# Kernel optimization log

Measured on AMD Instinct MI355X. Metric: run time of the kernel, lower is better.

The kernel has to match this reference:

```python
"""Hybrid parallel-branch decoder block (1 layer).

Residual stream x: (BATCH, SEQ, D_MODEL) float32; positions: (BATCH, SEQ) int32.
Layer:  h = RMSNorm(x)
        z = h @ W_in  -> [pool channels | q | k | v | gate_pool | gate_attn]
        a = multi-scale causal pooling mixer (4 groups, windows 2/4/8/16, pool - x,
            per-group linear map, per-channel scale)            -> D_MODEL wide
        b = sliding-window GQA (window 128, QK-norm, partial rotary, learned sinks)
                                                                -> D_MODEL wide
        x = x + W_out (sigmoid(gate_pool) * a + sigmoid(gate_attn) * b)
        x = x + ConvGLU-FFN(RMSNorm(x))   (up-proj -> causal depthwise conv w=3 -> SiLU gate -> down)
Output: (BATCH, SEQ, D_MODEL).
"""
import jax, jax.numpy as jnp
from jax import lax

D_MODEL = 1024
BATCH = 8
SEQ = 4096
DEPTH = 1

POOL_WINDOWS = (2, 4, 8, 16)
N_POOL_GROUPS = len(POOL_WINDOWS)
POOL_WIDTH = D_MODEL
POOL_GROUP = POOL_WIDTH // N_POOL_GROUPS
HEAD_DIM = 64
N_Q_HEADS = D_MODEL // HEAD_DIM
N_KV_HEADS = 2
GQA_GROUP = N_Q_HEADS // N_KV_HEADS
WINDOW = 128
BLOCK = 128
ROPE_DIM = HEAD_DIM // 4
ROPE_THETA = 500000.0
Q_WIDTH = N_Q_HEADS * HEAD_DIM
KV_WIDTH = N_KV_HEADS * HEAD_DIM
D_FF = 2816
CONV_WIDTH = 3
EPS = 1e-6
IN_WIDTH = POOL_WIDTH + Q_WIDTH + 2 * KV_WIDTH + 2 * D_MODEL


def rmsnorm(x, g):
    xf = x.astype(jnp.float32)
    r = lax.rsqrt(jnp.mean(xf * xf, axis=-1, keepdims=True) + EPS)
    return (xf * r * g.astype(jnp.float32)).astype(x.dtype)


def partial_rope(x, positions):
    half = ROPE_DIM // 2
    inv_freq = ROPE_THETA ** (-jnp.arange(0, ROPE_DIM, 2, dtype=jnp.float32) / ROPE_DIM)
    ang = positions.astype(jnp.float32)[..., None] * inv_freq
    cos = jnp.cos(ang)[:, :, None, :]
    sin = jnp.sin(ang)[:, :, None, :]
    xf = x.astype(jnp.float32)
    x1, x2, xp = xf[..., :half], xf[..., half:ROPE_DIM], xf[..., ROPE_DIM:]
    out = jnp.concatenate([x1 * cos - x2 * sin, x2 * cos + x1 * sin, xp], axis=-1)
    return out.astype(x.dtype)


def pool_mixer(u, w_pool, pool_scale):
    B, S, _ = u.shape
    ug = u.reshape(B, S, N_POOL_GROUPS, POOL_GROUP).astype(jnp.float32)
    cs = jnp.cumsum(ug, axis=1)
    t = jnp.arange(S, dtype=jnp.float32)
    pooled = []
    for g, w in enumerate(POOL_WINDOWS):
        csg = cs[:, :, g]
        shifted = jnp.pad(csg, ((0, 0), (w, 0), (0, 0)))[:, :S]
        count = jnp.minimum(t + 1.0, float(w))[None, :, None]
        pooled.append((csg - shifted) / count)
    pooled = jnp.stack(pooled, axis=2) - ug
    mixed = jnp.einsum('bsgc,gcd->bsgd', pooled.astype(u.dtype), w_pool)
    return mixed.reshape(B, S, POOL_WIDTH) * pool_scale


def swa_sink_attention(q, k, v, sinks):
    B, S = q.shape[0], q.shape[1]
    nb = S // BLOCK
    qb = q.reshape(B, nb, BLOCK, N_KV_HEADS, GQA_GROUP, HEAD_DIM)

    def band(t):
        tb = t.reshape(B, nb, BLOCK, N_KV_HEADS, HEAD_DIM)
        prev = jnp.pad(tb, ((0, 0), (1, 0), (0, 0), (0, 0), (0, 0)))[:, :-1]
        return jnp.concatenate([prev, tb], axis=2)

    kb, vb = band(k), band(v)
    s = jnp.einsum('bnqhgd,bnkhd->bhgnqk', qb, kb,
                   preferred_element_type=jnp.float32)
    q_pos = jnp.arange(BLOCK)[:, None] + BLOCK
    k_pos = jnp.arange(2 * BLOCK)[None, :]
    rel_ok = (k_pos <= q_pos) & (q_pos - k_pos < WINDOW)
    blk_ok = (jnp.arange(nb)[:, None, None] > 0) | (k_pos[None] >= BLOCK)
    mask = rel_ok[None] & blk_ok
    s = jnp.where(mask, s, -jnp.inf)
    sink = sinks.astype(jnp.float32).reshape(1, N_KV_HEADS, GQA_GROUP, 1, 1, 1)
    m = jnp.maximum(jnp.max(s, axis=-1, keepdims=True), sink)
    p = jnp.exp(s - m)
    denom = jnp.sum(p, axis=-1, keepdims=True) + jnp.exp(sink - m)
    probs = (p / denom).astype(v.dtype)
    out = jnp.einsum('bhgnqk,bnkhd->bnqhgd', probs, vb)
    return out.reshape(B, S, Q_WIDTH)


def causal_depthwise_conv(u, w, b):
    S = u.shape[1]
    up = jnp.pad(u, ((0, 0), (CONV_WIDTH - 1, 0), (0, 0)))
    y = b
    for j in range(CONV_WIDTH):
        y = y + w[j] * up[:, j:j + S]
    return y


def setup_inputs(seed: int = 0) -> dict:
    key = jax.random.key(seed)
    ks = jax.random.split(key, 18)
    f32 = jnp.float32
    nrm = lambda k, shape, s: jax.random.normal(k, shape, f32) * s
    x = jax.random.normal(ks[0], (BATCH, SEQ, D_MODEL), f32)
    offsets = jax.random.randint(ks[1], (BATCH, 1), 0, 1024, dtype=jnp.int32)
    positions = offsets + jnp.arange(SEQ, dtype=jnp.int32)[None, :]
    return {
        "x": x,
        "positions": positions,
        "attn_norm": 1.0 + nrm(ks[2], (DEPTH, D_MODEL), 0.05),
        "w_in": nrm(ks[3], (DEPTH, D_MODEL, IN_WIDTH), D_MODEL ** -0.5),
        "b_gate": nrm(ks[4], (DEPTH, 2 * D_MODEL), 0.1),
        "w_pool": nrm(ks[5], (DEPTH, N_POOL_GROUPS, POOL_GROUP, POOL_GROUP), POOL_GROUP ** -0.5),
        "pool_scale": 1.0 + nrm(ks[6], (DEPTH, POOL_WIDTH), 0.1),
        "q_norm": 1.0 + nrm(ks[7], (DEPTH, HEAD_DIM), 0.05),
        "k_norm": 1.0 + nrm(ks[8], (DEPTH, HEAD_DIM), 0.05),
        "sinks": nrm(ks[9], (DEPTH, N_Q_HEADS), 0.5),
        "w_out": nrm(ks[10], (DEPTH, D_MODEL, D_MODEL), D_MODEL ** -0.5),
        "ffn_norm": 1.0 + nrm(ks[11], (DEPTH, D_MODEL), 0.05),
        "w_up": nrm(ks[12], (DEPTH, D_MODEL, 2 * D_FF), D_MODEL ** -0.5),
        "conv_w": nrm(ks[13], (DEPTH, CONV_WIDTH, 2 * D_FF), CONV_WIDTH ** -0.5),
        "conv_b": nrm(ks[14], (DEPTH, 2 * D_FF), 0.02),
        "w_down": nrm(ks[15], (DEPTH, D_FF, D_MODEL), D_FF ** -0.5),
    }


def reference(x, positions, attn_norm, w_in, b_gate, w_pool, pool_scale, q_norm, k_norm,
              sinks, w_out, ffn_norm, w_up, conv_w, conv_b, w_down):
    B, S, _ = x.shape
    scale = HEAD_DIM ** -0.5
    for l in range(DEPTH):
        h = rmsnorm(x, attn_norm[l])
        z = h @ w_in[l]
        o1 = POOL_WIDTH
        o2 = o1 + Q_WIDTH
        o3 = o2 + KV_WIDTH
        o4 = o3 + KV_WIDTH
        u_pool = z[..., :o1]
        q = z[..., o1:o2].reshape(B, S, N_Q_HEADS, HEAD_DIM)
        k = z[..., o2:o3].reshape(B, S, N_KV_HEADS, HEAD_DIM)
        v = z[..., o3:o4].reshape(B, S, N_KV_HEADS, HEAD_DIM)
        gates = jax.nn.sigmoid((z[..., o4:] + b_gate[l]).astype(jnp.float32)).astype(x.dtype)
        g_pool, g_attn = gates[..., :D_MODEL], gates[..., D_MODEL:]

        a = pool_mixer(u_pool, w_pool[l], pool_scale[l])

        q = partial_rope(rmsnorm(q, q_norm[l]), positions) * scale
        k = partial_rope(rmsnorm(k, k_norm[l]), positions)
        b = swa_sink_attention(q, k, v, sinks[l])

        x = x + (g_pool * a + g_attn * b) @ w_out[l]

        h = rmsnorm(x, ffn_norm[l])
        up = causal_depthwise_conv(h @ w_up[l], conv_w[l], conv_b[l])
        gate, val = up[..., :D_FF], up[..., D_FF:]
        x = x + (jax.nn.silu(gate) * val) @ w_down[l]
    return x
```

## Files before the change

kernel.hip:

```cpp
#include <hip/hip_runtime.h>
#include <cstdio>
#include <cstdint>
#include <cmath>

#ifndef MK_N_LAUNCHES
#define MK_N_LAUNCHES 1
#endif

constexpr int DM = 1024, NBATCH = 8, SEQ = 4096, M = NBATCH * SEQ;
constexpr int NIN = 4352, DFF = 2816, NUP = 2 * DFF;
constexpr int ZQ = 1024, ZK = 2048, ZV = 2176, ZG = 2304;
constexpr float EPS = 1e-6f, LOG2E = 1.4426950408889634f;

#define GAS __attribute__((address_space(1)))
#define LAS __attribute__((address_space(3)))
typedef unsigned short bf16_t;
typedef unsigned v4u __attribute__((ext_vector_type(4)));
typedef float f32x4 __attribute__((ext_vector_type(4)));
typedef short bf16x8 __attribute__((ext_vector_type(8)));
typedef GAS unsigned gu32;
#define RLX_AGENT __ATOMIC_RELAXED, __HIP_MEMORY_SCOPE_AGENT
#define LDS_WAIT() asm volatile("s_waitcnt lgkmcnt(0)" ::: "memory")
#define VM_WAIT() asm volatile("s_waitcnt vmcnt(0)" ::: "memory")

// ... 94 lines not shown
        if (!has_next) break;
#pragma unroll
        for (int a = 0; a < 2; ++a)
#pragma unroll
            for (int b = 0; b < 2; ++b)
#pragma unroll
                for (int m = 0; m < 4; ++m)
#pragma unroll
                    for (int n = 0; n < 2; ++n) acc[a][b][m][n] = (f32x4){0.f, 0.f, 0.f, 0.f};
        cur = nxt; cA = nA; cB = nB; ++ui;
        if constexpr (ALIGN_EPI) { if (wr == 1) PG8_BAR; }
    }
    PG8_WAIT_V(0);
    if constexpr (!ALIGN_EPI) { if (wr == 0) PG8_BAR; }
    PG8_BAR;
#undef PG8_SA
#undef PG8_SB
#undef PG8_STAGE
#undef PG8_LDA
#undef PG8_LDB
#undef PG8_MMA
#undef PG8_WAIT_V
#undef PG8_WAIT_L
#undef PG8_BAR
#undef PG8_SCHED
}

struct EpiIn {
    static constexpr int BMODE = 2, AMODE = 0;
    const float* r1; const float* qn; const float* kn; const float* bg; bf16_t* U; bf16_t* Q; bf16_t* Kb; bf16_t* Vb; bf16_t* G;
    __device__ __forceinline__ void operator()(const f32x4 (&acc)[2][2][4][2], const Unit& u, int wr, int wc, int fr, int fq) const {
        const int row0 = u.pm * BM + wr * 64 + fr, hc = wc * 64 + 8 * fq, pn = u.pn;
        int mode, ld, coloff; bf16_t* base; const float* par = nullptr; float qs = 1.f;
        if (pn < 4) { mode = 0; base = U; ld = DM; coloff = pn * 256 + hc; }
        else if (pn < 8) { mode = 1; base = Q; ld = DM; coloff = (pn - 4) * 256 + hc; par = qn + 8 * fq; qs = 0.125f * LOG2E; }
        else if (pn == 8) { if (wc < 2) { mode = 1; base = Kb; ld = 128; coloff = hc; par = kn + 8 * fq; } else { mode = 0; base = Vb; ld = 128; coloff = hc - 128; } }
        else { mode = 2; base = G; ld = 2 * DM; coloff = (pn - 9) * 256 + hc; par = bg + coloff; }
        float rs[8];
#pragma unroll
        for (int e = 0; e < 8; ++e) rs[e] = r1[row0 + (e >> 2) * HALF + (e & 3) * 16];
        f32x4 pv[2][2];
#pragma unroll
        for (int bj = 0; bj < 2; ++bj)
#pragma unroll
            for (int n = 0; n < 2; ++n) pv[bj][n] = par ? *(const f32x4*)(par + 32 * bj + 4 * n) : (f32x4){0.f, 0.f, 0.f, 0.f};
        asm volatile("" : "+v"(rs[0]), "+v"(rs[1]), "+v"(rs[2]), "+v"(rs[3]), "+v"(rs[4]), "+v"(rs[5]), "+v"(rs[6]), "+v"(rs[7]));
        asm volatile("" : "+v"(pv[0][0]), "+v"(pv[0][1]), "+v"(pv[1][0]), "+v"(pv[1][1]));
#pragma unroll
        for (int e = 0; e < 8; ++e) { const int ai = e >> 2, m = e & 3; const int row = row0 + ai * HALF + m * 16;
            f32x4 v[2][2];
#pragma unroll
            for (int bj = 0; bj < 2; ++bj)
#pragma unroll
                for (int n = 0; n < 2; ++n) v[bj][n] = acc[ai][bj][m][n] * rs[e];
            if (mode == 1) { float ss = 0.f;
#pragma unroll
                for (int bj = 0; bj < 2; ++bj)
#pragma unroll
                    for (int n = 0; n < 2; ++n) ss += (v[bj][n][0] * v[bj][n][0] + v[bj][n][1] * v[bj][n][1]) + (v[bj][n][2] * v[bj][n][2] + v[bj][n][3] * v[bj][n][3]);
                ss += __shfl_xor(ss, 16); ss += __shfl_xor(ss, 32);
                const float rr = qs / sqrtf(ss * (1.f / 64.f) + EPS);
#pragma unroll
                for (int bj = 0; bj < 2; ++bj)
#pragma unroll
                    for (int n = 0; n < 2; ++n) v[bj][n] = v[bj][n] * rr * pv[bj][n]; }
            else if (mode == 2) {
#pragma unroll
                for (int bj = 0; bj < 2; ++bj)
#pragma unroll
                    for (int n = 0; n < 2; ++n)
#pragma unroll
                        for (int j = 0; j < 4; ++j) v[bj][n][j] = sigmoidf_(v[bj][n][j] + pv[bj][n][j]); }
            bf16_t* rowp = base + (size_t)row * ld + coloff;
#pragma unroll
            for (int bj = 0; bj < 2; ++bj) { v4u w; w.x = pk2(v[bj][0][0], v[bj][0][1]); w.y = pk2(v[bj][0][2], v[bj][0][3]); w.z = pk2(v[bj][1][0], v[bj][1][1]); w.w = pk2(v[bj][1][2], v[bj][1][3]);
                *(v4u*)(rowp + 32 * bj) = w; } }
    }
};
struct EpiRes {
    static constexpr int BMODE = 0, AMODE = 0;
    const float* base; float* out; int ldc;
    __device__ __forceinline__ void operator()(const f32x4 (&acc)[2][2][4][2], const Unit& u, int wr, int wc, int fr, int fq) const {
        const int row0 = u.pm * BM + wr * 64 + fr, col0 = u.pn * BM + wc * 32 + 4 * fq;
#pragma unroll
        for (int ai = 0; ai < 2; ++ai) { f32x4 b[4][2][2];
#pragma unroll
            for (int m = 0; m < 4; ++m)
#pragma unroll
                for (int bj = 0; bj < 2; ++bj)
#pragma unroll
                    for (int n = 0; n < 2; ++n) b[m][bj][n] = *(const f32x4*)(base + (size_t)(row0 + ai * HALF + m * 16) * ldc + col0 + bj * HALF + n * 16);
#pragma unroll
            for (int m = 0; m < 4; ++m) asm volatile("" : "+v"(b[m][0][0]), "+v"(b[m][0][1]), "+v"(b[m][1][0]), "+v"(b[m][1][1]));
#pragma unroll
            for (int m = 0; m < 4; ++m)
#pragma unroll
                for (int bj = 0; bj < 2; ++bj)
#pragma unroll
                    for (int n = 0; n < 2; ++n) *(f32x4*)(out + (size_t)(row0 + ai * HALF + m * 16) * ldc + col0 + bj * HALF + n * 16) = b[m][bj][n] + acc[ai][bj][m][n];
            asm volatile("" ::: "memory"); }
    }
};
struct EpiMix {
    static constexpr int BMODE = 1, AMODE = 0;
    const bf16_t* G; const bf16_t* BO; bf16_t* MIX;
    __device__ __forceinline__ void operator()(const f32x4 (&acc)[2][2][4][2], const Unit& u, int wr, int wc, int fr, int fq) const {
        const int row0 = u.pm * BM + wr * 64 + fr, col0 = u.pn * BM + wc * 32 + 8 * fq;
#pragma unroll
        for (int ai = 0; ai < 2; ++ai)
#pragma unroll
            for (int mh = 0; mh < 2; ++mh) { v4u gp[2][2], ga[2][2], bo[2][2];
#pragma unroll
                for (int mm = 0; mm < 2; ++mm)
#pragma unroll
                    for (int bj = 0; bj < 2; ++bj) { const size_t row = (size_t)(row0 + ai * HALF + (2 * mh + mm) * 16); const int c = col0 + bj * HALF;
                        gp[mm][bj] = *(const v4u*)(G + row * (2 * DM) + c); ga[mm][bj] = *(const v4u*)(G + row * (2 * DM) + DM + c); bo[mm][bj] = *(const v4u*)(BO + row * DM + c); }
                asm volatile("" : "+v"(gp[0][0]), "+v"(gp[0][1]), "+v"(gp[1][0]), "+v"(gp[1][1]), "+v"(ga[0][0]), "+v"(ga[0][1]), "+v"(ga[1][0]), "+v"(ga[1][1]));
                asm volatile("" : "+v"(bo[0][0]), "+v"(bo[0][1]), "+v"(bo[1][0]), "+v"(bo[1][1]));
#pragma unroll
                for (int mm = 0; mm < 2; ++mm)
#pragma unroll
                    for (int bj = 0; bj < 2; ++bj) { const int m = 2 * mh + mm; const size_t row = (size_t)(row0 + ai * HALF + m * 16); const int c = col0 + bj * HALF;
                        float p[8], a[8], b[8], o[8]; unpack8(gp[mm][bj], p); unpack8(ga[mm][bj], a); unpack8(bo[mm][bj], b);
                        const f32x4 a0 = acc[ai][bj][m][0], a1 = acc[ai][bj][m][1];
#pragma unroll
                        for (int j = 0; j < 4; ++j) { o[j] = p[j] * a0[j] + a[j] * b[j]; o[4 + j] = p[4 + j] * a1[j] + a[4 + j] * b[4 + j]; }
                        *(v4u*)(MIX + row * DM + c) = pack8(o); }
                asm volatile("" ::: "memory"); }
    }
};
struct EpiOut1 {
    static constexpr int BMODE = 1, AMODE = 0;
    const float* x; float* out; bf16_t* X1B; float* SSQ;
    __device__ __forceinline__ void operator()(const f32x4 (&acc)[2][2][4][2], const Unit& u, int wr, int wc, int fr, int fq) const {
        const int row0 = u.pm * BM + wr * 64 + fr, col0 = u.pn * BM + wc * 32 + 8 * fq;
#pragma unroll
        for (int ai = 0; ai < 2; ++ai) { f32x4 xv[4][2][2];
#pragma unroll
            for (int m = 0; m < 4; ++m)
#pragma unroll
                for (int bj = 0; bj < 2; ++bj) { const size_t off = (size_t)(row0 + ai * HALF + m * 16) * DM + col0 + bj * HALF; xv[m][bj][0] = *(const f32x4*)(x + off); xv[m][bj][1] = *(const f32x4*)(x + off + 4); }
#pragma unroll
            for (int m = 0; m < 4; ++m) asm volatile("" : "+v"(xv[m][0][0]), "+v"(xv[m][0][1]), "+v"(xv[m][1][0]), "+v"(xv[m][1][1]));
#pragma unroll
            for (int m = 0; m < 4; ++m) { const size_t row = (size_t)(row0 + ai * HALF + m * 16); float ss = 0.f;
#pragma unroll
                for (int bj = 0; bj < 2; ++bj) { const size_t off = row * DM + col0 + bj * HALF;
                    const f32x4 v0 = xv[m][bj][0] + acc[ai][bj][m][0], v1 = xv[m][bj][1] + acc[ai][bj][m][1];
                    *(f32x4*)(out + off) = v0; *(f32x4*)(out + off + 4) = v1;
                    ss += (v0[0] * v0[0] + v0[1] * v0[1]) + (v0[2] * v0[2] + v0[3] * v0[3]) + (v1[0] * v1[0] + v1[1] * v1[1]) + (v1[2] * v1[2] + v1[3] * v1[3]);
                    v4u w; w.x = pk2(v0[0], v0[1]); w.y = pk2(v0[2], v0[3]); w.z = pk2(v1[0], v1[1]); w.w = pk2(v1[2], v1[3]);
                    *(v4u*)(X1B + off) = w; }
                ss += __shfl_xor(ss, 16); ss += __shfl_xor(ss, 32);
                if (fq == 0) SSQ[row * 16 + u.pn * 4 + wc] = ss; }
            asm volatile("" ::: "memory"); }
    }
};
__device__ __forceinline__ float dpp_shr1(float v) { return __int_as_float(__builtin_amdgcn_update_dpp(0, __float_as_int(v), 0x111, 0xf, 0xf, true)); }
__device__ __forceinline__ f32x4 dpp_shr1(f32x4 v) { f32x4 r; r[0] = dpp_shr1(v[0]); r[1] = dpp_shr1(v[1]); r[2] = dpp_shr1(v[2]); r[3] = dpp_shr1(v[3]); return r; }
struct EpiConv {
    static constexpr int BMODE = 1, AMODE = 1;
    const float* ssq; const float* cw; const float* cb; bf16_t* HACT; float* Y01; float* HALO;
    __device__ __forceinline__ void operator()(f32x4 (&acc)[2][2][4][2], const Unit& u, int wr, int wc, int fr, int fq) const {
#define AE(e, bj, n) acc[(e) >> 2][bj][(e) & 3][n]
        const int trow0 = u.pm * BM + 128 * wr + 8 * fr, q = u.pm * 2 + wr, colg = u.pn * 128 + wc * 32 + 8 * fq;
        f32x4 sp[8], cwv[4][4];
#pragma unroll
        for (int e = 0; e < 8; ++e) sp[e] = *(const f32x4*)(ssq + (size_t)(trow0 + e) * 16 + 4 * fq);
#define LDCW(it) do { const int c = ((it) >> 1) * DFF + colg + 4 * ((it) & 1); cwv[it][0] = *(const f32x4*)(cw + c); cwv[it][1] = *(const f32x4*)(cw + NUP + c); cwv[it][2] = *(const f32x4*)(cw + 2 * NUP + c); cwv[it][3] = *(const f32x4*)(cb + c); } while (0)
        LDCW(0);
        asm volatile("" : "+v"(sp[0]), "+v"(sp[1]), "+v"(sp[2]), "+v"(sp[3]), "+v"(sp[4]), "+v"(sp[5]), "+v"(sp[6]), "+v"(sp[7]));
#pragma unroll
        for (int e = 0; e < 8; ++e) { float t = (sp[e].x + sp[e].y) + (sp[e].z + sp[e].w); t += __shfl_xor(t, 16); t += __shfl_xor(t, 32);
            const float r2 = 1.f / sqrtf(t * (1.f / 1024.f) + EPS);
#pragma unroll
            for (int bj = 0; bj < 2; ++bj) { AE(e, bj, 0) *= r2; AE(e, bj, 1) *= r2; }
            asm volatile("" : "+v"(AE(e, 0, 0)), "+v"(AE(e, 0, 1)), "+v"(AE(e, 1, 0)), "+v"(AE(e, 1, 1))); }
        if (fr == 15) {
#pragma unroll
            for (int e = 6; e < 8; ++e)
#pragma unroll
                for (int bj = 0; bj < 2; ++bj) { float* hp = HALO + ((size_t)(q * 2 + (e - 6)) * NUP + bj * DFF + colg); *(f32x4*)hp = AE(e, bj, 0); *(f32x4*)(hp + 4) = AE(e, bj, 1); } }
#pragma unroll
        for (int it = 0; it < 4; ++it) { const int bj = it >> 1, n = it & 1;
            asm volatile("" ::: "memory");
            if (it < 3) LDCW(it + 1);
            asm volatile("" : "+v"(cwv[it][0]), "+v"(cwv[it][1]), "+v"(cwv[it][2]), "+v"(cwv[it][3]));
            const f32x4 w0 = cwv[it][0], w1 = cwv[it][1], w2 = cwv[it][2], bb = cwv[it][3];
            const f32x4 p6 = dpp_shr1(AE(6, bj, n)), p7 = dpp_shr1(AE(7, bj, n));
#pragma unroll
            for (int e = 7; e >= 2; --e) AE(e, bj, n) = w2 * AE(e, bj, n) + (w1 * AE(e - 1, bj, n) + (w0 * AE(e - 2, bj, n) + bb));
            AE(1, bj, n) = w2 * AE(1, bj, n) + (w1 * AE(0, bj, n) + (w0 * p7 + bb));
            AE(0, bj, n) = w2 * AE(0, bj, n) + (w1 * p7 + (w0 * p6 + bb));
            asm volatile("" : "+v"(AE(0, bj, n)), "+v"(AE(1, bj, n)), "+v"(AE(2, bj, n)), "+v"(AE(3, bj, n)), "+v"(AE(4, bj, n)), "+v"(AE(5, bj, n)), "+v"(AE(6, bj, n)), "+v"(AE(7, bj, n))); }
#undef LDCW
        if (fr == 0) {
#pragma unroll
            for (int e = 0; e < 2; ++e)
#pragma unroll
                for (int bj = 0; bj < 2; ++bj) { float* yp = Y01 + ((size_t)(q * 2 + e) * NUP + bj * DFF + colg); *(f32x4*)yp = AE(e, bj, 0); *(f32x4*)(yp + 4) = AE(e, bj, 1); } }
#pragma unroll
        for (int e = 0; e < 8; ++e) { const f32x4 g0 = AE(e, 0, 0), g1 = AE(e, 0, 1), v0 = AE(e, 1, 0), v1 = AE(e, 1, 1); float o[8];
#pragma unroll
            for (int j = 0; j < 4; ++j) { o[j] = g0[j] * sigmoidf_(g0[j]) * v0[j]; o[4 + j] = g1[j] * sigmoidf_(g1[j]) * v1[j]; }
            *(v4u*)(HACT + (size_t)(trow0 + e) * DFF + colg) = pack8(o); asm volatile("" ::: "memory"); }
#undef AE
    }
};
}

constexpr int NWAVES = 8, NTHR = NWAVES * 64;
constexpr int N_PHASES = 13;
constexpr size_t MiB = 1u << 20;
constexpr size_t WS_CTL = 0, CTL_ZERO_BYTES = 1 * MiB;
constexpr size_t WS_R1 = 1 * MiB;
constexpr size_t WS_SSQ = 498 * MiB;
constexpr size_t WS_TAB = 2 * MiB;
constexpr size_t WS_WIN = 4 * MiB, WS_WP = 13 * MiB, WS_WO = 14 * MiB, WS_WU = 16 * MiB, WS_WD = 28 * MiB;
constexpr size_t WS_XB = 34 * MiB;
constexpr size_t WS_Z = 98 * MiB;
constexpr size_t WS_Y01 = WS_Z, WS_HALO = WS_Z + 16 * MiB, WS_HACT = WS_Z + 176 * MiB;
constexpr size_t WS_B = 370 * MiB;
constexpr size_t WS_AP = 434 * MiB;
constexpr size_t WS_END = 500 * MiB;
static_assert(WS_WIN + (size_t)NIN * DM * 2 <= WS_WP && WS_WU + (size_t)NUP * DM * 2 <= WS_WD && WS_WD + (size_t)DM * DFF * 2 <= WS_XB, "weights map");
static_assert(WS_Z + (size_t)M * NIN * 2 <= WS_B && WS_HACT + (size_t)M * DFF * 2 <= WS_SSQ && WS_AP + (size_t)M * DM * 2 <= WS_SSQ, "activation map");
constexpr int CW_BAR = 4096;
constexpr int RING_BYTES = 131072, LDSCTL_OFF = RING_BYTES, MISC_OFF = LDSCTL_OFF + 320, LDS_BYTES = 147456;

#define XB_TMO      128
#define XB_XCNT(j)  (256  + 64 * (j))
#define XB_XSUB(j)  (1280 + 64 * (j))
#define XB_XGEN(j)  (2304 + 64 * (j))
#define XB_TOP      3328
#define XB_TOPGEN   3392
#define XCD_BAR_WORDS 3456
#define XB_SPIN_CAP (1u << 18)
__device__ __forceinline__ unsigned xb_ld(unsigned* p)              { return __hip_atomic_load(p, __ATOMIC_RELAXED, __HIP_MEMORY_SCOPE_AGENT); }
__device__ __forceinline__ unsigned xb_add(unsigned* p, unsigned v) { return __hip_atomic_fetch_add(p, v, __ATOMIC_RELAXED, __HIP_MEMORY_SCOPE_AGENT); }
__device__ __forceinline__ unsigned xb_xcc_id() { return (unsigned)__builtin_amdgcn_s_getreg((3 << 11) | 20) & 0xFu; }
#define XB_SPIN(cond, bar) do { unsigned _sp = 0; while (cond) { __builtin_amdgcn_s_sleep(1); \
    if ((++_sp & 255u) == 0u) { if (xb_ld(&(bar)[XB_TMO])) break; if (_sp > XB_SPIN_CAP) { atomicAdd(&(bar)[XB_TMO], 1u); break; } } } } while (0)
struct XcdBarrier { unsigned* bar; unsigned x; volatile LAS unsigned* st; };
__device__ __forceinline__ XcdBarrier xcd_barrier_post(unsigned* bar, volatile LAS unsigned* st) {
    XcdBarrier b; b.bar = bar; b.x = xb_xcc_id(); b.st = st;
    if (threadIdx.x == 0) (void)xb_add(&bar[XB_XCNT(b.x)], 1u);
    return b;
}
__device__ __forceinline__ void xcd_barrier_complete(unsigned* bar, unsigned x, unsigned& nloc, unsigned& nx) {
    const unsigned G = gridDim.x * gridDim.y * gridDim.z;
    unsigned sum, cnt, mine, sp = 0u;
    for (;;) {
        sum = 0u; cnt = 0u; mine = 0u;
#pragma unroll
        for (unsigned j = 0; j < 16; ++j) { const unsigned c = xb_ld(&bar[XB_XCNT(j)]); sum += c; cnt += (c > 0u) ? 1u : 0u; mine = (j == x) ? c : mine; }
        if (sum == G) break;
        __builtin_amdgcn_s_sleep(1);
        if ((++sp & 255u) == 0u) { if (xb_ld(&bar[XB_TMO])) break; if (sp > XB_SPIN_CAP) { atomicAdd(&bar[XB_TMO], 1u); break; } }
    }
    nloc = mine > 0u ? mine : 1u; nx = cnt > 0u ? cnt : 1u;
}
__device__ __forceinline__ void xcd_barrier(const XcdBarrier& b) {
    asm volatile("s_waitcnt vmcnt(0)" ::: "memory");
    __syncthreads();
    if (threadIdx.x == 0) {
        unsigned* bar = b.bar;
        __builtin_amdgcn_s_waitcnt(0);
        unsigned nloc = b.st[0], nx = b.st[1];
        if (nloc == 0u) { xcd_barrier_complete(bar, b.x, nloc, nx); b.st[0] = nloc; b.st[1] = nx; }
        const unsigned old = xb_add(&bar[XB_XSUB(b.x)], 1u);
        const unsigned gen = old / nloc;
        if (old + 1u == (gen + 1u) * nloc) {
            __builtin_amdgcn_fence(__ATOMIC_RELEASE, "agent");
            asm volatile("s_waitcnt vmcnt(0)" ::: "memory");
            const unsigned og = xb_add(&bar[XB_TOP], 1u);
            const unsigned tg = og / nx;
            if (og + 1u == (tg + 1u) * nx) xb_add(&bar[XB_TOPGEN], 1u);
            else XB_SPIN(xb_ld(&bar[XB_TOPGEN]) == tg, bar);
            __builtin_amdgcn_fence(__ATOMIC_ACQUIRE, "agent");
            xb_add(&bar[XB_XGEN(b.x)], 1u);
            asm volatile("s_waitcnt vmcnt(0)" ::: "memory");
        } else {
            XB_SPIN(xb_ld(&bar[XB_XGEN(b.x)]) == gen, bar);
            __builtin_amdgcn_fence(__ATOMIC_ACQUIRE, "agent");
            asm volatile("s_waitcnt vmcnt(0)" ::: "memory");
        }
    }
    __syncthreads();
}

struct Frame {
    LAS unsigned char* lds; volatile LAS unsigned* MISC; gu32* ctl;
    int tid, lane, wave, vcu, G;
};
__device__ __forceinline__ float wave_sum(float v) {
#pragma unroll
    for (int o = 1; o < 64; o <<= 1) v += __shfl_xor(v, o);
    return v;
}

__device__ __forceinline__ void p0_transpose_item(const float* W, int K, int N, bf16_t* WT, const float* kscale, const float* nscale, LAS float* scr, int item, int lane) {
    const int nblk = N / 32, kb = item / nblk, nb = item % nblk, k0 = 64 * kb, n0 = 32 * nb;
    const float ns = nscale ? nscale[n0 + (lane & 31)] : 1.f;
#pragma unroll 8
    for (int i = 0; i < 32; ++i) { const int kk = 2 * i + (lane >> 5); const float ks = kscale ? kscale[k0 + kk] : 1.f; scr[kk * 33 + (lane & 31)] = W[(size_t)(k0 + kk) * N + n0 + (lane & 31)] * ks * ns; }
    LDS_WAIT(); asm volatile("" ::: "memory");
    const int c = lane & 7;
#pragma unroll
    for (int j = 0; j < 4; ++j) { const int n = (lane >> 3) + 8 * j; const LAS float* s = scr + (8 * c) * 33 + n;
        v4u o; o.x = pk2(s[0 * 33], s[1 * 33]); o.y = pk2(s[2 * 33], s[3 * 33]); o.z = pk2(s[4 * 33], s[5 * 33]); o.w = pk2(s[6 * 33], s[7 * 33]);
        *(GAS v4u*)(WT + (size_t)(n0 + n) * K + k0 + 8 * c) = o; }
    LDS_WAIT(); asm volatile("" ::: "memory");
}
__device__ __forceinline__ void row_bf16_rs(int lane, const float* xrow, bf16_t* orow, float* rs) {
    const GAS f32x4* xr = (const GAS f32x4*)xrow + lane;
    f32x4 v[4]; float s = 0.f;
#pragma unroll
    for (int j = 0; j < 4; ++j) { v[j] = xr[64 * j]; s += (v[j].x * v[j].x + v[j].y * v[j].y) + (v[j].z * v[j].z + v[j].w * v[j].w); }
    s = wave_sum(s);
    if (lane == 0) *rs = 1.f / sqrtf(s * (1.f / DM) + EPS);
    GAS unsigned long long* o8 = (GAS unsigned long long*)orow + lane;
#pragma unroll
    for (int j = 0; j < 4; ++j) o8[64 * j] = (unsigned long long)pk2(v[j].x, v[j].y) | ((unsigned long long)pk2(v[j].z, v[j].w) << 32);
}

typedef float f32x16 __attribute__((ext_vector_type(16)));
typedef short s16x4 __attribute__((ext_vector_type(4)));
constexpr int AT_KP = 72, AT_VP = 260;
constexpr int AT_K_OFF = 0, AT_V_OFF = 256 * AT_KP * 2, AT_W_OFF = 71680, AT_W_BYTES = 4608;
static_assert(AT_V_OFF + 64 * AT_VP * 2 <= AT_W_OFF && AT_W_OFF + 8 * AT_W_BYTES <= RING_BYTES, "attention LDS map");
__device__ __forceinline__ int crow16(int r, int hi) { return (r & 3) + 8 * (r >> 2) + 4 * hi; }
__device__ __forceinline__ void attn_phase(Frame& F, const bf16_t* Q, int ldq, const bf16_t* K, int ldk, const bf16_t* V, int ldv, const float* TAB, const float* sinks, bf16_t* BO) {
    LAS bf16_t* Ks = (LAS bf16_t*)(F.lds + AT_K_OFF); LAS bf16_t* Vt = (LAS bf16_t*)(F.lds + AT_V_OFF);
    LAS bf16_t* stg = (LAS bf16_t*)(F.lds + AT_W_OFF + F.wave * AT_W_BYTES); LAS float* wsf = (LAS float*)(F.lds + AT_W_OFF + F.wave * AT_W_BYTES + 4096);
    const int lane = F.lane, r32 = lane & 31, hi = lane >> 5;
    const float NEG = -INFINITY;
    for (int unit = F.vcu; unit < NBATCH * 32 * 2; unit += F.G) {
        const int kvh = unit & 1, nblk = (unit >> 1) & 31, b = unit >> 6;
        const long row0 = (long)b * SEQ + (long)nblk * 128;
        __syncthreads();
#pragma unroll
        for (int i = 0; i < 4; ++i) { const int c = F.tid + i * NTHR, r = c >> 3, ch = c & 7; const long grow = row0 - 128 + r; v4u kv = {0u, 0u, 0u, 0u}, vv = {0u, 0u, 0u, 0u};
            const bool live = grow >= (long)b * SEQ;
            if (live) { kv = *(const v4u*)(K + (size_t)grow * ldk + 64 * kvh + 8 * ch); vv = *(const v4u*)(V + (size_t)grow * ldv + 64 * kvh + 8 * ch); }
            {
                v4u pr; pr.x = __shfl_xor(kv.x, 1); pr.y = __shfl_xor(kv.y, 1); pr.z = __shfl_xor(kv.z, 1); pr.w = __shfl_xor(kv.w, 1);
                if (live && ch < 2) { float a[8], p[8], o[8]; unpack8(kv, a); unpack8(pr, p);
                    const float* tb = TAB + (size_t)grow * 16; const f32x4 c0 = *(const f32x4*)tb, c1 = *(const f32x4*)(tb + 4), s0 = *(const f32x4*)(tb + 8), s1 = *(const f32x4*)(tb + 12);
                    const float sg = ch == 0 ? -1.f : 1.f;
#pragma unroll
                    for (int j = 0; j < 4; ++j) { o[j] = a[j] * c0[j] + sg * p[j] * s0[j]; o[4 + j] = a[4 + j] * c1[j] + sg * p[4 + j] * s1[j]; }
                    kv = pack8(o); } }
            *(LAS v4u*)(Ks + r * AT_KP + 8 * ch) = kv;
            LAS bf16_t* vp = Vt + (8 * ch) * AT_VP + r;
            vp[0 * AT_VP] = (bf16_t)(vv.x & 0xffffu); vp[1 * AT_VP] = (bf16_t)(vv.x >> 16); vp[2 * AT_VP] = (bf16_t)(vv.y & 0xffffu); vp[3 * AT_VP] = (bf16_t)(vv.y >> 16);
            vp[4 * AT_VP] = (bf16_t)(vv.z & 0xffffu); vp[5 * AT_VP] = (bf16_t)(vv.z >> 16); vp[6 * AT_VP] = (bf16_t)(vv.w & 0xffffu); vp[7 * AT_VP] = (bf16_t)(vv.w >> 16); }
        __syncthreads();
        const int head = kvh * 8 + F.wave;
        const float sinkv = sinks[head] * LOG2E;
#pragma unroll 1
        for (int c = 0; c < 4; ++c) {
            const bf16_t* qp = Q + (size_t)(row0 + 32 * c + r32) * ldq + 64 * head + 8 * hi;
            bf16x8 qf[4];
#pragma unroll
            for (int s = 0; s < 4; ++s) qf[s] = *(const bf16x8*)(qp + 16 * s);
            {
                const float* tb = TAB + (size_t)(row0 + 32 * c + r32) * 16; const f32x4 c0 = *(const f32x4*)tb, c1 = *(const f32x4*)(tb + 4), s0 = *(const f32x4*)(tb + 8), s1 = *(const f32x4*)(tb + 12);
                const v4u w = __builtin_bit_cast(v4u, qf[0]); v4u pr; pr.x = __shfl_xor(w.x, 32); pr.y = __shfl_xor(w.y, 32); pr.z = __shfl_xor(w.z, 32); pr.w = __shfl_xor(w.w, 32);
                float a[8], p[8], o[8]; unpack8(w, a); unpack8(pr, p); const float sg = hi == 0 ? -1.f : 1.f;
#pragma unroll
                for (int j = 0; j < 4; ++j) { o[j] = a[j] * c0[j] + sg * p[j] * s0[j]; o[4 + j] = a[4 + j] * c1[j] + sg * p[4 + j] * s1[j]; }
                qf[0] = __builtin_bit_cast(bf16x8, pack8(o)); }
            f32x16 S[5];
#pragma unroll
            for (int t = 0; t < 5; ++t) {
#pragma unroll
                for (int r = 0; r < 16; ++r) S[t][r] = 0.f;
                const LAS bf16_t* kp = Ks + ((c + t) * 32 + r32) * AT_KP + 8 * hi;
#pragma unroll
                for (int s = 0; s < 4; ++s) { const bf16x8 kf = *(const LAS bf16x8*)(kp + 16 * s); S[t] = __builtin_amdgcn_mfma_f32_32x32x16_bf16(kf, qf[s], S[t], 0, 0, 0); }
            }
#pragma unroll
            for (int r = 0; r < 16; ++r) { const int jj = crow16(r, hi); if (!(jj > r32)) S[0][r] = NEG; if (!(jj <= r32)) S[4][r] = NEG; }
#pragma unroll
            for (int t = 0; t < 5; ++t) { if (nblk == 0 && c + t < 4) {
#pragma unroll
                for (int r = 0; r < 16; ++r) S[t][r] = NEG; } }
            float mx = NEG;
#pragma unroll
            for (int t = 0; t < 5; ++t)
#pragma unroll
                for (int r = 0; r < 16; ++r) mx = fmaxf(mx, S[t][r]);
            mx = fmaxf(mx, __shfl_xor(mx, 32)); mx = fmaxf(mx, sinkv);
            float l = 0.f;
#pragma unroll
            for (int t = 0; t < 5; ++t)
#pragma unroll
                for (int r = 0; r < 16; ++r) { const float p = __builtin_amdgcn_exp2f(S[t][r] - mx); S[t][r] = p; l += p; }
            l += __shfl_xor(l, 32); l += __builtin_amdgcn_exp2f(sinkv - mx);
            f32x16 O[2];
#pragma unroll
            for (int r = 0; r < 16; ++r) { O[0][r] = 0.f; O[1][r] = 0.f; }
#pragma unroll
            for (int t = 0; t < 5; ++t)
#pragma unroll
                for (int s = 0; s < 2; ++s) {
                    v4u pw; pw.x = pk2(S[t][8 * s + 0], S[t][8 * s + 1]); pw.y = pk2(S[t][8 * s + 2], S[t][8 * s + 3]); pw.z = pk2(S[t][8 * s + 4], S[t][8 * s + 5]); pw.w = pk2(S[t][8 * s + 6], S[t][8 * s + 7]);
                    const bf16x8 xs = __builtin_bit_cast(bf16x8, pw);
#pragma unroll
                    for (int d0 = 0; d0 < 2; ++d0) { const LAS bf16_t* vp = Vt + (32 * d0 + r32) * AT_VP + (c + t) * 32 + 16 * s + 4 * hi;
                        const s16x4 lo = *(const LAS s16x4*)vp, hh = *(const LAS s16x4*)(vp + 8);
                        const bf16x8 vf = __builtin_shufflevector(lo, hh, 0, 1, 2, 3, 4, 5, 6, 7);
                        O[d0] = __builtin_amdgcn_mfma_f32_32x32x16_bf16(xs, vf, O[d0], 0, 0, 0); }
                }
            asm volatile("s_waitcnt lgkmcnt(0)" ::: "memory");
            if (hi == 0) wsf[r32] = 1.f / l;
            asm volatile("s_waitcnt lgkmcnt(0)" ::: "memory");
#pragma unroll
            for (int r = 0; r < 16; ++r) { const int qi = crow16(r, hi); const float inv = wsf[qi];
                stg[qi * 64 + r32] = (bf16_t)f2bf(O[0][r] * inv); stg[qi * 64 + 32 + r32] = (bf16_t)f2bf(O[1][r] * inv); }
            asm volatile("s_waitcnt lgkmcnt(0)" ::: "memory");
#pragma unroll
            for (int i = 0; i < 4; ++i) { const int row = i * 8 + (lane >> 3), ch = lane & 7; const v4u v = *(const LAS v4u*)(stg + row * 64 + ch * 8);
                *(v4u*)(BO + (size_t)(row0 + 32 * c + row) * DM + 64 * head + 8 * ch) = v; }
            asm volatile("s_waitcnt lgkmcnt(0)" ::: "memory");
        }
    }
    __syncthreads();
}

struct Args { const void* in[16]; float* out; unsigned char* ws; double invf[8]; int ph_lo, ph_hi, li, pad; };

__global__ void __launch_bounds__(NTHR, 2) mega_fwd(Args args) {
    extern __shared__ __attribute__((aligned(16))) unsigned char lds[];
    Frame F;
    F.lds = (LAS unsigned char*)lds;
    F.MISC = (volatile LAS unsigned*)(F.lds + MISC_OFF);
    F.tid = threadIdx.x; F.lane = F.tid & 63; F.wave = __builtin_amdgcn_readfirstlane(F.tid >> 6);
    F.G = gridDim.x; { const int bx = blockIdx.x; F.vcu = (F.G % 8 == 0) ? (bx % 8) * (F.G / 8) + bx / 8 : bx; }
    unsigned char* ws = args.ws;
    F.ctl = (gu32*)(ws + WS_CTL);
    const float* x = (const float*)args.in[0]; const int* positions = (const int*)args.in[1]; const float* attn_norm = (const float*)args.in[2];
    const float* w_in = (const float*)args.in[3]; const float* b_gate = (const float*)args.in[4]; const float* w_pool = (const float*)args.in[5];
    const float* pool_scale = (const float*)args.in[6]; const float* q_norm = (const float*)args.in[7]; const float* k_norm = (const float*)args.in[8];
    const float* sinks = (const float*)args.in[9]; const float* w_out = (const float*)args.in[10]; const float* ffn_norm = (const float*)args.in[11];
    const float* w_up = (const float*)args.in[12]; const float* conv_w = (const float*)args.in[13]; const float* conv_b = (const float*)args.in[14];
    const float* w_down = (const float*)args.in[15];
    float* out = args.out;
    float* R1 = (float*)(ws + WS_R1); float* SSQ = (float*)(ws + WS_SSQ); float* TAB = (float*)(ws + WS_TAB);
    bf16_t* Win_t = (bf16_t*)(ws + WS_WIN); bf16_t* Wp_t = (bf16_t*)(ws + WS_WP); bf16_t* Wo_t = (bf16_t*)(ws + WS_WO); bf16_t* Wu_t = (bf16_t*)(ws + WS_WU); bf16_t* Wd_t = (bf16_t*)(ws + WS_WD);
    bf16_t* XB = (bf16_t*)(ws + WS_XB); bf16_t* U = (bf16_t*)(ws + WS_Z); bf16_t* QB = (bf16_t*)(ws + WS_Z + 64 * MiB); bf16_t* KB = (bf16_t*)(ws + WS_Z + 128 * MiB); bf16_t* VB = (bf16_t*)(ws + WS_Z + 136 * MiB); bf16_t* GB = (bf16_t*)(ws + WS_Z + 144 * MiB); float* Y01 = (float*)(ws + WS_Y01); float* HALO = (float*)(ws + WS_HALO); bf16_t* HACT = (bf16_t*)(ws + WS_HACT);
    bf16_t* BO = (bf16_t*)(ws + WS_B); bf16_t* AP = (bf16_t*)(ws + WS_AP);

    for (int u = F.tid; u < (LDS_BYTES - LDSCTL_OFF) / 4; u += NTHR) ((LAS unsigned*)(F.lds + LDSCTL_OFF))[u] = 0u;
    __syncthreads();
    XcdBarrier bar; bar.bar = (unsigned*)(F.ctl + CW_BAR); bar.x = 0; bar.st = nullptr;
    if (MK_N_LAUNCHES == 1) bar = xcd_barrier_post((unsigned*)(F.ctl + CW_BAR), F.MISC + 8);
#define GRID_BAR() do { if (MK_N_LAUNCHES == 1) xcd_barrier(bar); } while (0)
    const int lo = args.ph_lo, hi = args.ph_hi;
#define IN(k) (lo <= (k) && (k) < hi)
#define BOTH(k) (IN(k) && IN((k) + 1))
    const int gt = F.vcu * NTHR + F.tid, GT = F.G * NTHR;
    const int gw = F.vcu * NWAVES + F.wave, NGW = F.G * NWAVES;

    if (IN(0)) {
        LAS float* scr = (LAS float*)(F.lds + F.wave * 16384);
        constexpr int I_IN = (DM / 64) * (NIN / 32), I_P = (256 / 64) * (256 / 32), I_O = (DM / 64) * (DM / 32), I_U = (DM / 64) * (NUP / 32), I_D = (DFF / 64) * (DM / 32);
        constexpr int NITEMS = I_IN + 4 * I_P + I_O + I_U + I_D;
        for (int it = gw; it < NITEMS; it += NGW) {
            int r = it;
            if (r < I_IN) { p0_transpose_item(w_in, DM, NIN, Win_t, attn_norm, nullptr, scr, r, F.lane); continue; } r -= I_IN;
            if (r < 4 * I_P) { const int g = r / I_P; p0_transpose_item(w_pool + (size_t)g * 65536, 256, 256, Wp_t + (size_t)g * 65536, nullptr, pool_scale + 256 * g, scr, r % I_P, F.lane); continue; } r -= 4 * I_P;
            if (r < I_O) { p0_transpose_item(w_out, DM, DM, Wo_t, nullptr, nullptr, scr, r, F.lane); continue; } r -= I_O;
            if (r < I_U) { p0_transpose_item(w_up, DM, NUP, Wu_t, ffn_norm, nullptr, scr, r, F.lane); continue; } r -= I_U;
            p0_transpose_item(w_down, DFF, DM, Wd_t, nullptr, nullptr, scr, r, F.lane);
        }
        for (int m = gw; m < M; m += NGW) row_bf16_rs(F.lane, x + (size_t)m * DM, XB + (size_t)m * DM, R1 + m);
        for (int idx = gt; idx < M * 8; idx += GT) { const int m = idx >> 3, j = idx & 7;
            double rev = (double)positions[m] * args.invf[j]; rev -= floor(rev); const float fr = (float)rev;
            TAB[(size_t)m * 16 + j] = __builtin_amdgcn_cosf(fr); TAB[(size_t)m * 16 + 8 + j] = __builtin_amdgcn_sinf(fr); }
        if (BOTH(0)) GRID_BAR();
    }
    if (IN(1)) {
        pg8::Gemm g{DM, DM, DM, (size_t)128 * DM * 2, (size_t)32 * DM * 2};
        pg8::TileOrder S; S.init(M / 256, NIN / 256, F.G, (int)blockIdx.x, XB, Win_t, (size_t)256 * DM * 2, (size_t)256 * DM * 2, 0);
        pg8::EpiIn E{R1, q_norm, k_norm, b_gate, U, QB, KB, VB, GB};
        pg8::gemm_phase<pg8::EpiIn, pg8::TileOrder, true>(F.lds, g, S, E);
        if (BOTH(1)) GRID_BAR();
    }
    if (IN(2)) {
        bf16_t* P = XB;
        for (int idx = gt; idx < M * 128; idx += GT) { const int m = idx >> 7, ch = idx & 127, g = ch >> 5, w = 2 << g, t = m & (SEQ - 1), cnt = (t + 1 < w) ? t + 1 : w;
            float a[8], u0[8];
#pragma unroll
            for (int j = 0; j < 8; ++j) a[j] = 0.f;
            for (int k = 0; k < cnt; ++k) { float f[8]; unpack8(*(const v4u*)(U + (size_t)(m - k) * DM + 8 * ch), f);
#pragma unroll
                for (int j = 0; j < 8; ++j) { a[j] += f[j]; if (k == 0) u0[j] = f[j]; } }
            const float ic = 1.f / (float)cnt;
#pragma unroll
            for (int j = 0; j < 8; ++j) a[j] = a[j] * ic - u0[j];
            *(v4u*)(P + (size_t)m * DM + 8 * ch) = pack8(a); }
        if (BOTH(2)) GRID_BAR();
    }
    if (IN(3)) {
        attn_phase(F, QB, DM, KB, 128, VB, 128, TAB, sinks, BO);
        if (BOTH(3)) GRID_BAR();
    }
    if (IN(4)) {
        pg8::Gemm g{DM, 256, 256, (size_t)128 * DM * 2, (size_t)128 * 256 * 2};
        pg8::TileOrder S; S.init(M / 256, 4, F.G, (int)blockIdx.x, XB, Wp_t, (size_t)256 * DM * 2, (size_t)256 * 256 * 2, (size_t)256 * 2);
        pg8::EpiMix E{GB, BO, AP};
        pg8::gemm_phase<pg8::EpiMix, pg8::TileOrder, true>(F.lds, g, S, E);
        if (BOTH(4)) GRID_BAR();
    }
    if (IN(6)) {
        pg8::Gemm g{DM, DM, DM, (size_t)128 * DM * 2, (size_t)128 * DM * 2};
        pg8::TileOrder S; S.init(M / 256, DM / 256, F.G, (int)blockIdx.x, AP, Wo_t, (size_t)256 * DM * 2, (size_t)256 * DM * 2, 0);
        pg8::EpiOut1 E{x, out, XB, SSQ};
        pg8::gemm_phase<pg8::EpiOut1, pg8::TileOrder, true>(F.lds, g, S, E);
        if (BOTH(6)) GRID_BAR();
    }
    if (IN(8)) {
        pg8::Gemm g{DM, DM, DM, (size_t)4 * DM * 2, (size_t)DFF * DM * 2};
        pg8::TileOrder S; S.init(M / 256, DFF / 128, F.G, (int)blockIdx.x, XB, Wu_t, (size_t)256 * DM * 2, (size_t)128 * DM * 2, 0);
        pg8::EpiConv E{SSQ, conv_w, conv_b, HACT, Y01, HALO};
        pg8::gemm_phase<pg8::EpiConv, pg8::TileOrder, true>(F.lds, g, S, E);
        if (BOTH(8)) GRID_BAR();
    }
    if (IN(9)) {
        for (int idx = gt; idx < 256 * (DFF / 8); idx += GT) { const int q = idx / (DFF / 8), c8 = idx - q * (DFF / 8);
            if ((q & 31) == 0) continue;
            float y0[16], y1[16];
#pragma unroll
            for (int h = 0; h < 2; ++h)
#pragma unroll
                for (int v = 0; v < 2; ++v) { const int c = h * DFF + 8 * c8 + 4 * v;
                    const f32x4 a0 = *(const f32x4*)(Y01 + (size_t)(q * 2 + 0) * NUP + c), a1 = *(const f32x4*)(Y01 + (size_t)(q * 2 + 1) * NUP + c);
                    const f32x4 h6 = *(const f32x4*)(HALO + (size_t)((q - 1) * 2 + 0) * NUP + c), h7 = *(const f32x4*)(HALO + (size_t)((q - 1) * 2 + 1) * NUP + c);
                    const f32x4 w0 = *(const f32x4*)(conv_w + c), w1 = *(const f32x4*)(conv_w + NUP + c);
                    const f32x4 r0 = a0 + w1 * h7 + w0 * h6, r1 = a1 + w0 * h7;
#pragma unroll
                    for (int j = 0; j < 4; ++j) { y0[8 * h + 4 * v + j] = r0[j]; y1[8 * h + 4 * v + j] = r1[j]; } }
            float o0[8], o1[8];
#pragma unroll
            for (int j = 0; j < 8; ++j) { o0[j] = y0[j] * sigmoidf_(y0[j]) * y0[8 + j]; o1[j] = y1[j] * sigmoidf_(y1[j]) * y1[8 + j]; }
            *(v4u*)(HACT + (size_t)(q * 128 + 0) * DFF + 8 * c8) = pack8(o0); *(v4u*)(HACT + (size_t)(q * 128 + 1) * DFF + 8 * c8) = pack8(o1); }
        if (BOTH(9)) GRID_BAR();
    }
    if (IN(12)) {
        pg8::Gemm g{DFF, DFF, DFF, (size_t)128 * DFF * 2, (size_t)128 * DFF * 2};
        pg8::TileOrder S; S.init(M / 256, DM / 256, F.G, (int)blockIdx.x, HACT, Wd_t, (size_t)256 * DFF * 2, (size_t)256 * DFF * 2, 0);
        pg8::EpiRes E{out, out, DM};
        pg8::gemm_phase<pg8::EpiRes, pg8::TileOrder, true>(F.lds, g, S, E);
    }
#undef IN
#undef BOTH
}

extern "C" void kernel_launch(void* const* d_in, const int* in_sizes, int n_in, void* d_out, int out_size, void* d_ws, size_t ws_size, hipStream_t stream) {
    static int grid = 0;
    if (grid == 0) {
        if (n_in != 16 || in_sizes[0] != M * DM || out_size != M * DM || ws_size < WS_END) { fprintf(stderr, "kernel_launch: unexpected shapes (n_in %d, in0 %d, out %d, ws %zu); nothing launched\n", n_in, n_in > 0 ? in_sizes[0] : -1, out_size, ws_size); grid = -1; return; }
        int dev = 0, cus = 0, per_cu = 0;
        if (hipGetDevice(&dev) != hipSuccess || hipDeviceGetAttribute(&cus, hipDeviceAttributeMultiprocessorCount, dev) != hipSuccess) { grid = -1; return; }
        if (hipFuncSetAttribute((const void*)mega_fwd, hipFuncAttributeMaxDynamicSharedMemorySize, LDS_BYTES) != hipSuccess) { fprintf(stderr, "kernel_launch: hipFuncSetAttribute failed\n"); grid = -1; return; }
        if (hipOccupancyMaxActiveBlocksPerMultiprocessor(&per_cu, (const void*)mega_fwd, NTHR, LDS_BYTES) != hipSuccess || per_cu < 1) { fprintf(stderr, "kernel_launch: occupancy query reports %d blocks per CU\n", per_cu); (void)hipGetLastError(); grid = -1; return; }
        grid = cus;
    }
    if (grid < 0) return;
    if (hipMemsetAsync((char*)d_ws + WS_CTL, 0, CTL_ZERO_BYTES, stream) != hipSuccess) return;
    Args a{};
    for (int i = 0; i < 16; ++i) a.in[i] = d_in[i];
    a.out = (float*)d_out; a.ws = (unsigned char*)d_ws;
    for (int j = 0; j < 8; ++j) a.invf[j] = std::pow(500000.0, -(double)j / 8.0) / 6.283185307179586476925;
    if (MK_N_LAUNCHES == 1) { a.ph_lo = 0; a.ph_hi = N_PHASES; a.li = 0; hipLaunchKernelGGL(mega_fwd, dim3(grid), dim3(NTHR), LDS_BYTES, stream, a); }
    else for (int p = 0; p < N_PHASES; ++p) { a.ph_lo = p; a.ph_hi = p + 1; a.li = p; hipLaunchKernelGGL(mega_fwd, dim3(grid), dim3(NTHR), LDS_BYTES, stream, a); }
}
```

Measured before the change: 1.274 ms.

## Merge pool-prep with attention phase, fold conv-GLU into down-proj, batch loads

Several changes land together. The pool prep now uses a sliding-window sum over 8-token blocks and runs in the same phase as attention, which removes one grid barrier. The conv+SiLU-GLU step runs per tile inside the down-projection phase instead of in its own barrier-separated phase. The weight transpose and the RMSNorm row conversion issue all their loads before using them, to increase memory-level parallelism. A PROBE_HI debug launch path and per-launch barrier offsets are also added. The risk is a race: each block computes HACT only for the rows of its own tiles, while the down-proj GEMM may read rows produced by other blocks with no grid barrier in between.

Result: faster. 1.127 ms (-11.5%).

```diff
diff --git a/kernel.hip b/kernel.hip
--- a/kernel.hip
+++ b/kernel.hip
@@ -420,8 +420,13 @@
 __device__ __forceinline__ void p0_transpose_item(const float* W, int K, int N, bf16_t* WT, const float* kscale, const float* nscale, LAS float* scr, int item, int lane) {
     const int nblk = N / 32, kb = item / nblk, nb = item % nblk, k0 = 64 * kb, n0 = 32 * nb;
     const float ns = nscale ? nscale[n0 + (lane & 31)] : 1.f;
-#pragma unroll 8
-    for (int i = 0; i < 32; ++i) { const int kk = 2 * i + (lane >> 5); const float ks = kscale ? kscale[k0 + kk] : 1.f; scr[kk * 33 + (lane & 31)] = W[(size_t)(k0 + kk) * N + n0 + (lane & 31)] * ks * ns; }
+    float wv[32];
+#pragma unroll
+    for (int i = 0; i < 32; ++i) wv[i] = W[(size_t)(k0 + 2 * i + (lane >> 5)) * N + n0 + (lane & 31)];
+#pragma unroll
+    for (int i = 0; i < 32; i += 8) asm volatile("" : "+v"(wv[i]), "+v"(wv[i + 1]), "+v"(wv[i + 2]), "+v"(wv[i + 3]), "+v"(wv[i + 4]), "+v"(wv[i + 5]), "+v"(wv[i + 6]), "+v"(wv[i + 7]));
+#pragma unroll
+    for (int i = 0; i < 32; ++i) { const int kk = 2 * i + (lane >> 5); const float ks = kscale ? kscale[k0 + kk] : 1.f; scr[kk * 33 + (lane & 31)] = wv[i] * ks * ns; }
     LDS_WAIT(); asm volatile("" ::: "memory");
     const int c = lane & 7;
 #pragma unroll
@@ -545,6 +550,49 @@
         }
     }
     __syncthreads();
+}
+
+template <int G_> __device__ __forceinline__ void pool_prep_item(const bf16_t* U, bf16_t* P, int tb, int ch) {
+    constexpr int W = 2 << G_, NR = 8 + W - 1;
+    const int t0 = tb * 8, ts0 = t0 & (SEQ - 1);
+    v4u rows[NR];
+#pragma unroll
+    for (int k = 0; k < NR; ++k) { const int tseq = ts0 - (W - 1) + k; rows[k] = (v4u){0u, 0u, 0u, 0u}; if (tseq >= 0) rows[k] = *(const v4u*)(U + (size_t)(t0 - (W - 1) + k) * DM + 8 * ch); }
+    float s[8];
+#pragma unroll
+    for (int j = 0; j < 8; ++j) s[j] = 0.f;
+#pragma unroll
+    for (int k = 0; k < W; ++k) { float f[8]; unpack8(rows[k], f);
+#pragma unroll
+        for (int j = 0; j < 8; ++j) s[j] += f[j]; }
+#pragma unroll
+    for (int t = 0; t < 8; ++t) { float u[8]; unpack8(rows[t + W - 1], u);
+        if (t > 0) { float o[8]; unpack8(rows[t - 1], o);
+#pragma unroll
+            for (int j = 0; j < 8; ++j) s[j] += u[j] - o[j]; }
+        const int cnt = (ts0 + t + 1 < W) ? ts0 + t + 1 : W; const float ic = 1.f / (float)cnt; float r[8];
+#pragma unroll
+        for (int j = 0; j < 8; ++j) r[j] = s[j] * ic - u[j];
+        *(v4u*)(P + (size_t)(t0 + t) * DM + 8 * ch) = pack8(r); }
+}
+
+__device__ __forceinline__ void rows4_bf16_rs(int lane, const float* xrow, bf16_t* orow, float* rs) {
+    f32x4 v[4][4];
+#pragma unroll
+    for (int r = 0; r < 4; ++r)
+#pragma unroll
+        for (int j = 0; j < 4; ++j) v[r][j] = *((const GAS f32x4*)(xrow + (size_t)r * DM) + lane + 64 * j);
+#pragma unroll
+    for (int r = 0; r < 4; ++r) asm volatile("" : "+v"(v[r][0]), "+v"(v[r][1]), "+v"(v[r][2]), "+v"(v[r][3]));
+#pragma unroll
+    for (int r = 0; r < 4; ++r) { float s = 0.f;
+#pragma unroll
+        for (int j = 0; j < 4; ++j) s += (v[r][j].x * v[r][j].x + v[r][j].y * v[r][j].y) + (v[r][j].z * v[r][j].z + v[r][j].w * v[r][j].w);
+        s = wave_sum(s);
+        if (lane == 0) rs[r] = 1.f / sqrtf(s * (1.f / DM) + EPS);
+        GAS unsigned long long* o8 = (GAS unsigned long long*)(orow + (size_t)r * DM) + lane;
+#pragma unroll
+        for (int j = 0; j < 4; ++j) o8[64 * j] = (unsigned long long)pk2(v[r][j].x, v[r][j].y) | ((unsigned long long)pk2(v[r][j].z, v[r][j].w) << 32); }
 }
 
 struct Args { const void* in[16]; float* out; unsigned char* ws; double invf[8]; int ph_lo, ph_hi, li, pad; };
@@ -572,8 +620,8 @@
 
     for (int u = F.tid; u < (LDS_BYTES - LDSCTL_OFF) / 4; u += NTHR) ((LAS unsigned*)(F.lds + LDSCTL_OFF))[u] = 0u;
     __syncthreads();
-    XcdBarrier bar; bar.bar = (unsigned*)(F.ctl + CW_BAR); bar.x = 0; bar.st = nullptr;
-    if (MK_N_LAUNCHES == 1) bar = xcd_barrier_post((unsigned*)(F.ctl + CW_BAR), F.MISC + 8);
+    XcdBarrier bar; bar.bar = (unsigned*)(F.ctl + CW_BAR) + args.li * XCD_BAR_WORDS; bar.x = 0; bar.st = nullptr;
+    if (MK_N_LAUNCHES == 1) bar = xcd_barrier_post((unsigned*)(F.ctl + CW_BAR) + args.li * XCD_BAR_WORDS, F.MISC + 8);
 #define GRID_BAR() do { if (MK_N_LAUNCHES == 1) xcd_barrier(bar); } while (0)
     const int lo = args.ph_lo, hi = args.ph_hi;
 #define IN(k) (lo <= (k) && (k) < hi)
@@ -593,7 +641,7 @@
             if (r < I_U) { p0_transpose_item(w_up, DM, NUP, Wu_t, ffn_norm, nullptr, scr, r, F.lane); continue; } r -= I_U;
             p0_transpose_item(w_down, DFF, DM, Wd_t, nullptr, nullptr, scr, r, F.lane);
         }
-        for (int m = gw; m < M; m += NGW) row_bf16_rs(F.lane, x + (size_t)m * DM, XB + (size_t)m * DM, R1 + m);
+        for (int m = 4 * gw; m < M; m += 4 * NGW) rows4_bf16_rs(F.lane, x + (size_t)m * DM, XB + (size_t)m * DM, R1 + m);
         for (int idx = gt; idx < M * 8; idx += GT) { const int m = idx >> 3, j = idx & 7;
             double rev = (double)positions[m] * args.invf[j]; rev -= floor(rev); const float fr = (float)rev;
             TAB[(size_t)m * 16 + j] = __builtin_amdgcn_cosf(fr); TAB[(size_t)m * 16 + 8 + j] = __builtin_amdgcn_sinf(fr); }
@@ -608,22 +656,10 @@
     }
     if (IN(2)) {
         bf16_t* P = XB;
-        for (int idx = gt; idx < M * 128; idx += GT) { const int m = idx >> 7, ch = idx & 127, g = ch >> 5, w = 2 << g, t = m & (SEQ - 1), cnt = (t + 1 < w) ? t + 1 : w;
-            float a[8], u0[8];
-#pragma unroll
-            for (int j = 0; j < 8; ++j) a[j] = 0.f;
-            for (int k = 0; k < cnt; ++k) { float f[8]; unpack8(*(const v4u*)(U + (size_t)(m - k) * DM + 8 * ch), f);
-#pragma unroll
-                for (int j = 0; j < 8; ++j) { a[j] += f[j]; if (k == 0) u0[j] = f[j]; } }
-            const float ic = 1.f / (float)cnt;
-#pragma unroll
-            for (int j = 0; j < 8; ++j) a[j] = a[j] * ic - u0[j];
-            *(v4u*)(P + (size_t)m * DM + 8 * ch) = pack8(a); }
+        for (int wi = gw; wi < 8192; wi += NGW) { const int g = wi >> 11, tb = 2 * (wi & 2047) + (F.lane >> 5), ch = 32 * g + (F.lane & 31);
+            if (g == 0) pool_prep_item<0>(U, P, tb, ch); else if (g == 1) pool_prep_item<1>(U, P, tb, ch); else if (g == 2) pool_prep_item<2>(U, P, tb, ch); else pool_prep_item<3>(U, P, tb, ch); }
+        attn_phase(F, QB, DM, KB, 128, VB, 128, TAB, sinks, BO);
         if (BOTH(2)) GRID_BAR();
-    }
-    if (IN(3)) {
-        attn_phase(F, QB, DM, KB, 128, VB, 128, TAB, sinks, BO);
-        if (BOTH(3)) GRID_BAR();
     }
     if (IN(4)) {
         pg8::Gemm g{DM, 256, 256, (size_t)128 * DM * 2, (size_t)128 * 256 * 2};
@@ -646,29 +682,29 @@
         pg8::gemm_phase<pg8::EpiConv, pg8::TileOrder, true>(F.lds, g, S, E);
         if (BOTH(8)) GRID_BAR();
     }
-    if (IN(9)) {
-        for (int idx = gt; idx < 256 * (DFF / 8); idx += GT) { const int q = idx / (DFF / 8), c8 = idx - q * (DFF / 8);
-            if ((q & 31) == 0) continue;
-            float y0[16], y1[16];
-#pragma unroll
-            for (int h = 0; h < 2; ++h)
-#pragma unroll
-                for (int v = 0; v < 2; ++v) { const int c = h * DFF + 8 * c8 + 4 * v;
-                    const f32x4 a0 = *(const f32x4*)(Y01 + (size_t)(q * 2 + 0) * NUP + c), a1 = *(const f32x4*)(Y01 + (size_t)(q * 2 + 1) * NUP + c);
-                    const f32x4 h6 = *(const f32x4*)(HALO + (size_t)((q - 1) * 2 + 0) * NUP + c), h7 = *(const f32x4*)(HALO + (size_t)((q - 1) * 2 + 1) * NUP + c);
-                    const f32x4 w0 = *(const f32x4*)(conv_w + c), w1 = *(const f32x4*)(conv_w + NUP + c);
-                    const f32x4 r0 = a0 + w1 * h7 + w0 * h6, r1 = a1 + w0 * h7;
-#pragma unroll
-                    for (int j = 0; j < 4; ++j) { y0[8 * h + 4 * v + j] = r0[j]; y1[8 * h + 4 * v + j] = r1[j]; } }
-            float o0[8], o1[8];
-#pragma unroll
-            for (int j = 0; j < 8; ++j) { o0[j] = y0[j] * sigmoidf_(y0[j]) * y0[8 + j]; o1[j] = y1[j] * sigmoidf_(y1[j]) * y1[8 + j]; }
-            *(v4u*)(HACT + (size_t)(q * 128 + 0) * DFF + 8 * c8) = pack8(o0); *(v4u*)(HACT + (size_t)(q * 128 + 1) * DFF + 8 * c8) = pack8(o1); }
-        if (BOTH(9)) GRID_BAR();
-    }
     if (IN(12)) {
         pg8::Gemm g{DFF, DFF, DFF, (size_t)128 * DFF * 2, (size_t)128 * DFF * 2};
         pg8::TileOrder S; S.init(M / 256, DM / 256, F.G, (int)blockIdx.x, HACT, Wd_t, (size_t)256 * DFF * 2, (size_t)256 * DFF * 2, 0);
+        { pg8::Unit fu;
+          for (int ui = 0; S.next(ui, fu); ++ui)
+            for (int idx = F.tid; idx < 2 * (DFF / 8); idx += NTHR) { const int q = fu.pm * 2 + idx / (DFF / 8), c8 = idx % (DFF / 8);
+                if ((q & 31) == 0) continue;
+                float y0[16], y1[16];
+#pragma unroll
+                for (int h = 0; h < 2; ++h)
+#pragma unroll
+                    for (int v = 0; v < 2; ++v) { const int c = h * DFF + 8 * c8 + 4 * v;
+                        const f32x4 a0 = *(const f32x4*)(Y01 + (size_t)(q * 2 + 0) * NUP + c), a1 = *(const f32x4*)(Y01 + (size_t)(q * 2 + 1) * NUP + c);
+                        const f32x4 h6 = *(const f32x4*)(HALO + (size_t)((q - 1) * 2 + 0) * NUP + c), h7 = *(const f32x4*)(HALO + (size_t)((q - 1) * 2 + 1) * NUP + c);
+                        const f32x4 w0 = *(const f32x4*)(conv_w + c), w1 = *(const f32x4*)(conv_w + NUP + c);
+                        const f32x4 r0 = a0 + w1 * h7 + w0 * h6, r1 = a1 + w0 * h7;
+#pragma unroll
+                        for (int j = 0; j < 4; ++j) { y0[8 * h + 4 * v + j] = r0[j]; y1[8 * h + 4 * v + j] = r1[j]; } }
+                float o0[8], o1[8];
+#pragma unroll
+                for (int j = 0; j < 8; ++j) { o0[j] = y0[j] * sigmoidf_(y0[j]) * y0[8 + j]; o1[j] = y1[j] * sigmoidf_(y1[j]) * y1[8 + j]; }
+                *(v4u*)(HACT + (size_t)(q * 128 + 0) * DFF + 8 * c8) = pack8(o0); *(v4u*)(HACT + (size_t)(q * 128 + 1) * DFF + 8 * c8) = pack8(o1); }
+          VM_WAIT(); __syncthreads(); }
         pg8::EpiRes E{out, out, DM};
         pg8::gemm_phase<pg8::EpiRes, pg8::TileOrder, true>(F.lds, g, S, E);
     }
@@ -692,6 +728,9 @@
     for (int i = 0; i < 16; ++i) a.in[i] = d_in[i];
     a.out = (float*)d_out; a.ws = (unsigned char*)d_ws;
     for (int j = 0; j < 8; ++j) a.invf[j] = std::pow(500000.0, -(double)j / 8.0) / 6.283185307179586476925;
+#ifdef PROBE_HI
+    a.ph_lo = 0; a.ph_hi = PROBE_HI; a.li = 1; hipLaunchKernelGGL(mega_fwd, dim3(grid), dim3(NTHR), LDS_BYTES, stream, a);
+#endif
     if (MK_N_LAUNCHES == 1) { a.ph_lo = 0; a.ph_hi = N_PHASES; a.li = 0; hipLaunchKernelGGL(mega_fwd, dim3(grid), dim3(NTHR), LDS_BYTES, stream, a); }
     else for (int p = 0; p < N_PHASES; ++p) { a.ph_lo = p; a.ph_hi = p + 1; a.li = p; hipLaunchKernelGGL(mega_fwd, dim3(grid), dim3(NTHR), LDS_BYTES, stream, a); }
 }
```
